# Kernel tuning notes

Hardware: AMD Instinct MI355X
Metric: run time of the kernel (lower is better)

The kernel has to match this reference:

```python
"""One inference step (prompt group + sample group) of a hybrid gated-parallel decoder trunk.

Per layer (post-norm, DeepNorm residual scaling, adaLN conditioning on c):
  x <- LN1(alpha*x + 0.5*g1*SwiGLU_1(x*(1+s1)+b1))            (macaron half-step FFN)
  u  = x*(1+s2)+b2
  x <- LN2(alpha*x + g2*W_out(sig(gA)*P_A(RG-LRU branch) + sig(gB)*P_B(chunk-gMLP branch)))
  x <- LN3(alpha*x + 0.5*g3*SwiGLU_2(x*(1+s3)+b3))            (macaron half-step FFN)
The two token mixers read the same modulated input u through ONE combined input projection
whose columns are split into [rnn_x | rnn_gate | gmlp_u | gmlp_v | gate_A | gate_B].

Inputs:
  x_prompt   (BATCH, SEQ, D_MODEL)          positions 0..SEQ-1
  x_sample   (DEC_BATCH, DEC_SEQ, D_MODEL)  positions PAST_LEN..PAST_LEN+DEC_SEQ-1
  state_conv (DEPTH, DEC_BATCH, CONV_W-1, D_RNN)  last 3 conv-input rows of the RG-LRU branch
  state_h    (DEPTH, DEC_BATCH, D_RNN)            RG-LRU hidden state after PAST_LEN tokens
  c_prompt   (BATCH, D_MODEL), c_sample (DEC_BATCH, D_MODEL)  conditioning vectors
  weights (leading DEPTH axis).
Outputs (tuple):
  y_prompt        (BATCH, SEQ, D_MODEL)
  y_sample        (DEC_BATCH, DEC_SEQ, D_MODEL)
  new_conv_prompt (DEPTH, BATCH, CONV_W-1, D_RNN)
  new_h_prompt    (DEPTH, BATCH, D_RNN)
  new_conv_sample (DEPTH, DEC_BATCH, CONV_W-1, D_RNN)
  new_h_sample    (DEPTH, DEC_BATCH, D_RNN)
  new_v_sample    (DEPTH, DEC_BATCH, DEC_SEQ, D_GMLP)  normalised v rows of the new chunk
"""
import jax, jax.numpy as jnp
from jax import lax

D_MODEL = 2048
BATCH = 4
SEQ = 2048
DEPTH = 1
DEC_BATCH = 128
DEC_SEQ = 4

D_RNN = D_MODEL // 2
RNN_BLOCKS = 16
RNN_BW = D_RNN // RNN_BLOCKS
CONV_W = 4
LRU_C = 8.0
D_GMLP = D_MODEL // 2
CHUNK = 128
GMLP_GROUPS = 8
GMLP_GW = D_GMLP // GMLP_GROUPS
D_FF = 5632
ALPHA = (2.0 * DEPTH) ** 0.25
BETA = (8.0 * DEPTH) ** -0.25
LN_EPS = 1e-5
N_MOD = 9
IN_COLS = 2 * D_RNN + 2 * D_GMLP + 2 * D_MODEL


def layer_norm(x, g, b):
    xf = x.astype(jnp.float32)
    mu = jnp.mean(xf, axis=-1, keepdims=True)
    var = jnp.mean(jnp.square(xf - mu), axis=-1, keepdims=True)
    y = (xf - mu) * lax.rsqrt(var + LN_EPS)
    return (y * g.astype(jnp.float32) + b.astype(jnp.float32)).astype(x.dtype)


def swiglu(u, w_gu, w_down):
    gv = u @ w_gu
    g, v = jnp.split(gv, 2, axis=-1)
    return (jax.nn.silu(g) * v) @ w_down


def causal_conv(xpad, w, b):
    T = xpad.shape[1] - CONV_W + 1
    out = b
    for k in range(CONV_W):
        out = out + xpad[:, k:k + T] * w[k]
    return out


def rg_lru(x, h0, wa, ba, wx, bx, lam, reset_first):
    B, T, _ = x.shape
    f32 = jnp.float32
    xf = x.astype(f32)
    xb = xf.reshape(B, T, RNN_BLOCKS, RNN_BW)
    r = jax.nn.sigmoid(jnp.einsum('btnd,nde->btne', xb, wa.astype(f32)).reshape(B, T, D_RNN) + ba.astype(f32))
    i = jax.nn.sigmoid(jnp.einsum('btnd,nde->btne', xb, wx.astype(f32)).reshape(B, T, D_RNN) + bx.astype(f32))
    log_a = -LRU_C * r * jax.nn.softplus(-lam.astype(f32))
    a = jnp.exp(log_a)
    mult = jnp.sqrt(-jnp.expm1(2.0 * log_a))
    if reset_first:
        mult = jnp.where((jnp.arange(T) == 0)[None, :, None], 1.0, mult)
    bt = mult * i * xf

    def step(h, ab):
        a_t, b_t = ab
        h = a_t * h + b_t
        return h, h

    hT, ys = lax.scan(step, h0.astype(f32), (jnp.swapaxes(a, 0, 1), jnp.swapaxes(bt, 0, 1)))
    return jnp.swapaxes(ys, 0, 1), hT


def chunk_spatial_mix(v, w_s, b_s):
    B, T, _ = v.shape
    n = min(T, CHUNK)
    mask = jnp.tril(jnp.ones((n, n), dtype=bool))
    w = jnp.where(mask[None], w_s[:, :n, :n], 0.0)
    vb = v.reshape(B, T // n, n, GMLP_GROUPS, GMLP_GW)
    s = jnp.einsum('gts,bcsgd->bctgd', w, vb) + jnp.transpose(b_s[:, :n])[None, None, :, :, None]
    return s.reshape(B, T, D_GMLP)


def token_mixing(u, conv_buf, h0, reset_first, p):
    proj = u @ p['w_in']
    o1 = D_RNN
    o2 = o1 + D_RNN
    o3 = o2 + D_GMLP
    o4 = o3 + D_GMLP
    o5 = o4 + D_MODEL
    xr, gr, gu, gv, ga, gb = (proj[..., :o1], proj[..., o1:o2], proj[..., o2:o3],
                              proj[..., o3:o4], proj[..., o4:o5], proj[..., o5:])
    xpad = jnp.concatenate([conv_buf.astype(xr.dtype), xr], axis=1)
    new_buf = xpad[:, -(CONV_W - 1):]
    xc = causal_conv(xpad, p['conv_w'], p['conv_b'])
    y_lru, hT = rg_lru(xc, h0, p['lru_wa'], p['lru_ba'], p['lru_wx'], p['lru_bx'], p['lru_lambda'], reset_first)
    y_a = (y_lru.astype(u.dtype) * jax.nn.gelu(gr)) @ p['w_pa']
    vn = layer_norm(gv, p['gmlp_ln_g'], p['gmlp_ln_b'])
    s = chunk_spatial_mix(vn, p['gmlp_ws'], p['gmlp_bs'])
    y_b = (gu * s) @ p['w_pb']
    m = jax.nn.sigmoid(ga) * y_a + jax.nn.sigmoid(gb) * y_b
    return m @ p['w_out'], new_buf, hT.astype(u.dtype), vn


def decoder_layer(x, c, conv_buf, h0, reset_first, p):
    mod = jax.nn.silu(c) @ p['w_ada'] + p['b_ada']
    mod = mod.reshape(c.shape[0], 1, N_MOD, D_MODEL)
    sh1, sc1, g1, sh2, sc2, g2, sh3, sc3, g3 = [mod[:, :, k] for k in range(N_MOD)]
    ln_g, ln_b = p['ln_g'], p['ln_b']
    u = x * (1.0 + sc1) + sh1
    x = layer_norm(ALPHA * x + 0.5 * g1 * swiglu(u, p['ffn1_w_gu'], p['ffn1_w_down']), ln_g[0], ln_b[0])
    u = x * (1.0 + sc2) + sh2
    mix, new_buf, hT, vn = token_mixing(u, conv_buf, h0, reset_first, p)
    x = layer_norm(ALPHA * x + g2 * mix, ln_g[1], ln_b[1])
    u = x * (1.0 + sc3) + sh3
    x = layer_norm(ALPHA * x + 0.5 * g3 * swiglu(u, p['ffn2_w_gu'], p['ffn2_w_down']), ln_g[2], ln_b[2])
    return x, new_buf, hT, vn


def setup_inputs(seed: int = 0) -> dict:
    key = jax.random.key(seed)
    ks = jax.random.split(key, 32)
    f32 = jnp.float32
    L = DEPTH

    def nrm(k, shape, scale):
        return jax.random.normal(k, shape, f32) * scale

    a8 = jax.random.uniform(ks[20], (L, D_RNN), f32, 0.9, 0.999)
    a = a8 ** (1.0 / LRU_C)
    lam = jnp.log(a) - jnp.log1p(-a)
    return {
        'x_prompt': nrm(ks[0], (BATCH, SEQ, D_MODEL), 1.0),
        'x_sample': nrm(ks[1], (DEC_BATCH, DEC_SEQ, D_MODEL), 1.0),
        'state_conv': nrm(ks[2], (L, DEC_BATCH, CONV_W - 1, D_RNN), 1.0),
        'state_h': nrm(ks[3], (L, DEC_BATCH, D_RNN), 0.5),
        'c_prompt': nrm(ks[4], (BATCH, D_MODEL), 1.0),
        'c_sample': nrm(ks[5], (DEC_BATCH, D_MODEL), 1.0),
        'w_ada': nrm(ks[6], (L, D_MODEL, N_MOD * D_MODEL), 0.5 * D_MODEL ** -0.5),
        'b_ada': nrm(ks[7], (L, N_MOD * D_MODEL), 0.02),
        'ffn1_w_gu': nrm(ks[8], (L, D_MODEL, 2 * D_FF), D_MODEL ** -0.5),
        'ffn1_w_down': nrm(ks[9], (L, D_FF, D_MODEL), BETA * D_FF ** -0.5),
        'ffn2_w_gu': nrm(ks[10], (L, D_MODEL, 2 * D_FF), D_MODEL ** -0.5),
        'ffn2_w_down': nrm(ks[11], (L, D_FF, D_MODEL), BETA * D_FF ** -0.5),
        'w_in': nrm(ks[12], (L, D_MODEL, IN_COLS), D_MODEL ** -0.5),
        'conv_w': nrm(ks[13], (L, CONV_W, D_RNN), CONV_W ** -0.5),
        'conv_b': nrm(ks[14], (L, D_RNN), 0.02),
        'lru_wa': nrm(ks[15], (L, RNN_BLOCKS, RNN_BW, RNN_BW), RNN_BW ** -0.5),
        'lru_ba': nrm(ks[16], (L, D_RNN), 0.02),
        'lru_wx': nrm(ks[17], (L, RNN_BLOCKS, RNN_BW, RNN_BW), RNN_BW ** -0.5),
        'lru_bx': nrm(ks[18], (L, D_RNN), 0.02),
        'lru_lambda': lam,
        'gmlp_ln_g': 1.0 + nrm(ks[21], (L, D_GMLP), 0.02),
        'gmlp_ln_b': nrm(ks[22], (L, D_GMLP), 0.02),
        'gmlp_ws': nrm(ks[23], (L, GMLP_GROUPS, CHUNK, CHUNK), CHUNK ** -0.5),
        'gmlp_bs': 1.0 + nrm(ks[24], (L, GMLP_GROUPS, CHUNK), 0.1),
        'w_pa': nrm(ks[25], (L, D_RNN, D_MODEL), D_RNN ** -0.5),
        'w_pb': nrm(ks[26], (L, D_GMLP, D_MODEL), D_GMLP ** -0.5),
        'w_out': nrm(ks[27], (L, D_MODEL, D_MODEL), BETA * D_MODEL ** -0.5),
        'ln_g': 1.0 + nrm(ks[28], (L, 3, D_MODEL), 0.02),
        'ln_b': nrm(ks[29], (L, 3, D_MODEL), 0.02),
    }


def reference(x_prompt, x_sample, state_conv, state_h, c_prompt, c_sample,
              w_ada, b_ada, ffn1_w_gu, ffn1_w_down, ffn2_w_gu, ffn2_w_down,
              w_in, conv_w, conv_b, lru_wa, lru_ba, lru_wx, lru_bx, lru_lambda,
              gmlp_ln_g, gmlp_ln_b, gmlp_ws, gmlp_bs, w_pa, w_pb, w_out, ln_g, ln_b):
    yp, ys = x_prompt, x_sample
    bp = x_prompt.shape[0]
    conv_p, h_p, conv_s, h_s, v_s = [], [], [], [], []
    for l in range(DEPTH):
        p = {
            'w_ada': w_ada[l], 'b_ada': b_ada[l],
            'ffn1_w_gu': ffn1_w_gu[l], 'ffn1_w_down': ffn1_w_down[l],
            'ffn2_w_gu': ffn2_w_gu[l], 'ffn2_w_down': ffn2_w_down[l],
            'w_in': w_in[l], 'conv_w': conv_w[l], 'conv_b': conv_b[l],
            'lru_wa': lru_wa[l], 'lru_ba': lru_ba[l], 'lru_wx': lru_wx[l], 'lru_bx': lru_bx[l],
            'lru_lambda': lru_lambda[l],
            'gmlp_ln_g': gmlp_ln_g[l], 'gmlp_ln_b': gmlp_ln_b[l],
            'gmlp_ws': gmlp_ws[l], 'gmlp_bs': gmlp_bs[l],
            'w_pa': w_pa[l], 'w_pb': w_pb[l], 'w_out': w_out[l],
            'ln_g': ln_g[l], 'ln_b': ln_b[l],
        }
        zero_buf = jnp.zeros((bp, CONV_W - 1, D_RNN), x_prompt.dtype)
        zero_h = jnp.zeros((bp, D_RNN), jnp.float32)
        yp, cbp, hbp, _ = decoder_layer(yp, c_prompt, zero_buf, zero_h, True, p)
        ys, cbs, hbs, vns = decoder_layer(ys, c_sample, state_conv[l], state_h[l], False, p)
        conv_p.append(cbp)
        h_p.append(hbp)
        conv_s.append(cbs)
        h_s.append(hbs)
        v_s.append(vns)
    return (yp, ys, jnp.stack(conv_p), jnp.stack(h_p), jnp.stack(conv_s), jnp.stack(h_s), jnp.stack(v_s))
```

## Files before the change

kernel.hip:

```cpp
#include <hip/hip_runtime.h>
#include <hip/hip_cooperative_groups.h>
#include <cstdio>
#include <cstdint>
namespace cg = cooperative_groups;

#define REPEAT_PH -1
#ifndef ONE_LAUNCH
#define ONE_LAUNCH 1
#endif

#define LAS __attribute__((address_space(3)))
typedef unsigned short bf16_t;
typedef short bf16x8 __attribute__((ext_vector_type(8)));
typedef float f32x4 __attribute__((ext_vector_type(4)));
typedef float f32x2 __attribute__((ext_vector_type(2)));
typedef unsigned u32x4 __attribute__((ext_vector_type(4)));
typedef unsigned u32x2 __attribute__((ext_vector_type(2)));

constexpr int DM = 2048, NP = 8192, NS = 512, MR = NP + NS, DFF = 5632, DR = 1024, INC = 8192, NMOD = 9 * DM;
constexpr int SEQ = 2048, NSEG = 32, SEGL = 64;
constexpr float ALPHA = 1.189207115002721f;
constexpr float LN_EPS = 1e-5f;
constexpr int NWAVES = 8;

constexpr size_t MiB = 1u << 20;
constexpr size_t OFF_W1GU = 1 * MiB, OFF_W1D = 45 * MiB, OFF_W2GU = 67 * MiB, OFF_W2D = 111 * MiB, OFF_WIN = 133 * MiB, OFF_WPAB = 165 * MiB, OFF_WOUT = 173 * MiB;
constexpr size_t OFF_WLRU = 181 * MiB, OFF_SC = 182 * MiB, OFF_MOD = 183 * MiB, OFF_U = 201 * MiB, OFF_YAB = 235 * MiB, OFF_X = 269 * MiB, OFF_HP = 337 * MiB, OFF_WADA = 473 * MiB;
constexpr size_t OFF_HL = OFF_WADA, OFF_PP = OFF_WADA + 32 * MiB, OFF_SEG = OFF_WADA + 64 * MiB, WS_END = 545 * MiB;

constexpr size_t O_Y = 0, O_CP = 17825792, O_HP = 17838080, O_CS = 17842176, O_HS = 18235392, O_VS = 18366464;

constexpr int LDS_BYTES = 131072 + 1024 + 64;

__device__ __forceinline__ unsigned f2bf(float f) { unsigned u = __builtin_bit_cast(unsigned, f); return (u + 0x7fffu + ((u >> 16) & 1u)) >> 16; }
__device__ __forceinline__ unsigned pk2(float lo, float hi) { return f2bf(lo) | (f2bf(hi) << 16); }
__device__ __forceinline__ float bflo(unsigned w) { return __builtin_bit_cast(float, w << 16); }
__device__ __forceinline__ float bfhi(unsigned w) { return __builtin_bit_cast(float, w & 0xffff0000u); }
__device__ __forceinline__ float bf2f(bf16_t b) { return __builtin_bit_cast(float, ((unsigned)b) << 16); }
__device__ __forceinline__ float wave_sum(float v) {
#pragma unroll
    for (int o = 1; o < 64; o <<= 1) v += __shfl_xor(v, o);
    return v;
}
__device__ __forceinline__ float sigmoid_fast(float x) { return __builtin_amdgcn_rcpf(1.0f + __expf(-x)); }
__device__ __forceinline__ float gelu_tanh(float x) { const float z = 0.7978845608028654f * (x + 0.044715f * x * x * x); return x * sigmoid_fast(2.0f * z); }
__device__ __forceinline__ int modrow(int r) { return r < NP ? (r >> 11) : 4 + ((r - NP) >> 2); }
#define LDS_WAIT() asm volatile("s_waitcnt lgkmcnt(0)" ::: "memory")

namespace pg8 {
constexpr int BM = 256, BK = 64, HALF = 128, HTB = HALF * BK * 2, STAGE_BYTES = 8 * HTB, NXCD = 8, WGM = 8;
__host__ __device__ __forceinline__ int lds_byte(int r, int c) { const int st = (r >> 4) * 2 + (c >> 5), rr = r & 15, cc = c & 31, ob = rr * 64 + cc * 2; return st * 1024 + (ob ^ (((ob >> 9) & 1) << 5)); }
__host__ __device__ __forceinline__ void stage_rc(int b, int& R, int& C) { const int st = b / 1024, sb = b % 1024, swz = sb ^ (((sb >> 9) & 1) << 5); R = (st >> 1) * 16 + swz / 64; C = (st & 1) * 32 + (swz % 64) / 2; }
__host__ __device__ __forceinline__ int perm32(int rho) { const int n = rho >> 4, i = rho & 15; return 8 * (i >> 2) + 4 * n + (i & 3); }

struct Unit { const char* a; const char* b; int nt, pm, pn, ks; };
struct Gemm { int lda, ldb; };

struct TileSched {
    const char* A; const char* Bt; size_t tA, tB;
    int nM, nN, nt, nwg, G, c, s_pm0, s_nM, s_splits, s_nt;
    __device__ void init(const bf16_t* A_, const bf16_t* Bt_, int lda, int ldb, int M, int N, int K, int G_, int c_) {
        A = (const char*)A_; Bt = (const char*)Bt_; tA = (size_t)BM * lda * 2; tB = (size_t)BM * ldb * 2; nM = M / BM; nN = N / BM; nt = K / BK; nwg = nM * nN; G = G_; c = c_; s_pm0 = 0; s_nM = 0; s_splits = 0; s_nt = 0; }
    __device__ bool next(int i, Unit& u) const {
        long L = (long)i * G + c;
        if (L < nwg) {
            int wgid = (int)L; { const int q = nwg / NXCD, r = nwg % NXCD, xcd = wgid % NXCD, off = wgid / NXCD; wgid = (xcd < r ? xcd * (q + 1) : r * (q + 1) + (xcd - r) * q) + off; }
            const int nig = WGM * nN, gid = wgid / nig, fm = gid * WGM, gsz = (nM - fm) < WGM ? (nM - fm) : WGM;
            u.pm = fm + ((wgid % nig) % gsz); u.pn = (wgid % nig) / gsz; u.nt = nt; u.ks = -1;
            u.a = A + (size_t)u.pm * tA; u.b = Bt + (size_t)u.pn * tB; return true; }
        L -= nwg; const int per = s_nM * nN;
        if (L >= (long)per * s_splits) return false;
        const int ks = (int)L / per, rem = (int)L % per;
        u.pm = s_pm0 + rem % s_nM; u.pn = rem / s_nM; u.nt = s_nt; u.ks = ks;
        u.a = A + (size_t)u.pm * tA + (size_t)ks * s_nt * (BK * 2); u.b = Bt + (size_t)u.pn * tB + (size_t)ks * s_nt * (BK * 2); return true;
    }
};

__device__ __forceinline__ unsigned cvt_pk_bf16(float lo, float hi) { unsigned r; asm volatile("v_cvt_pk_bf16_f32 %0, %1, %2" : "=v"(r) : "v"(lo), "v"(hi)); return r; }

struct EpiF32 {
    static constexpr bool PERM = false, HAS_MID = false;
    float* C; int ldc; const float* bias;
    __device__ __forceinline__ void mid(f32x4 (&acc)[2][2][4][2], const Unit& u, int wr, int wc, int fr, int fq) const {}
    __device__ __forceinline__ void operator()(const f32x4 (&acc)[2][2][4][2], const Unit& u, int wr, int wc, int fr, int fq) const {
        const int row0 = u.pm * BM + wr * 64 + fr, col0 = u.pn * BM + wc * 32 + 4 * fq;
        f32x4 bv[2][2];
#pragma unroll
        for (int bj = 0; bj < 2; ++bj)
#pragma unroll
            for (int n = 0; n < 2; ++n) bv[bj][n] = *(const f32x4*)(bias + col0 + bj * HALF + n * 16);
#pragma unroll
        for (int ai = 0; ai < 2; ++ai)
#pragma unroll
            for (int m = 0; m < 4; ++m) { float* rowp = C + (size_t)(row0 + ai * HALF + m * 16) * ldc + col0;
#pragma unroll
                for (int bj = 0; bj < 2; ++bj)
#pragma unroll
                    for (int n = 0; n < 2; ++n) *(f32x4*)(rowp + bj * HALF + n * 16) = acc[ai][bj][m][n] + bv[bj][n]; }
    }
};
struct EpiBf16 {
    static constexpr bool PERM = true, HAS_MID = false;
    bf16_t* O; int ldc;
    __device__ __forceinline__ void mid(f32x4 (&acc)[2][2][4][2], const Unit& u, int wr, int wc, int fr, int fq) const {}
    __device__ __forceinline__ void operator()(const f32x4 (&acc)[2][2][4][2], const Unit& u, int wr, int wc, int fr, int fq) const {
        const int row0 = u.pm * BM + wr * 64 + fr, col0 = u.pn * BM + wc * 32 + 8 * fq;
#pragma unroll
        for (int ai = 0; ai < 2; ++ai)
#pragma unroll
            for (int m = 0; m < 4; ++m) { bf16_t* rowp = O + (size_t)(row0 + ai * HALF + m * 16) * ldc + col0;
#pragma unroll
                for (int bj = 0; bj < 2; ++bj) { const f32x4 v0 = acc[ai][bj][m][0], v1 = acc[ai][bj][m][1];
                    u32x4 w; w.x = cvt_pk_bf16(v0[0], v0[1]); w.y = cvt_pk_bf16(v0[2], v0[3]); w.z = cvt_pk_bf16(v1[0], v1[1]); w.w = cvt_pk_bf16(v1[2], v1[3]);
                    *(u32x4*)(rowp + bj * HALF) = w; } }
    }
};
struct EpiSwiglu {
    static constexpr bool PERM = true, HAS_MID = false;
    bf16_t* H;
    __device__ __forceinline__ void mid(f32x4 (&acc)[2][2][4][2], const Unit& u, int wr, int wc, int fr, int fq) const {}
    __device__ __forceinline__ void operator()(const f32x4 (&acc)[2][2][4][2], const Unit& u, int wr, int wc, int fr, int fq) const {
        const int row0 = u.pm * BM + wr * 64 + fr, col0 = u.pn * HALF + wc * 32 + 8 * fq;
#pragma unroll
        for (int ai = 0; ai < 2; ++ai)
#pragma unroll
            for (int m = 0; m < 4; ++m) { bf16_t* rowp = H + (size_t)(row0 + ai * HALF + m * 16) * DFF + col0;
                float o[8];
#pragma unroll
                for (int n = 0; n < 2; ++n)
#pragma unroll
                    for (int j = 0; j < 4; ++j) { const float g = acc[ai][0][m][n][j], v = acc[ai][1][m][n][j]; o[n * 4 + j] = g * sigmoid_fast(g) * v; }
                u32x4 w; w.x = cvt_pk_bf16(o[0], o[1]); w.y = cvt_pk_bf16(o[2], o[3]); w.z = cvt_pk_bf16(o[4], o[5]); w.w = cvt_pk_bf16(o[6], o[7]);
                *(u32x4*)rowp = w; }
    }
};
struct EpiResid {
    static constexpr bool PERM = false, HAS_MID = false;
    const float* xp; const float* xs; float* X; const float* MOD; int gk; float coef; float* PART;
    __device__ __forceinline__ void mid(f32x4 (&acc)[2][2][4][2], const Unit& u, int wr, int wc, int fr, int fq) const {}
    __device__ __forceinline__ void operator()(const f32x4 (&acc)[2][2][4][2], const Unit& u, int wr, int wc, int fr, int fq) const {
        const int row0 = u.pm * BM + wr * 64 + fr, col0 = u.pn * BM + wc * 32 + 4 * fq;
        if (u.ks >= 0) {
#pragma unroll
            for (int ai = 0; ai < 2; ++ai)
#pragma unroll
                for (int m = 0; m < 4; ++m) { float* orow = PART + ((size_t)u.ks * NS + (row0 + ai * HALF + m * 16 - NP)) * DM + col0;
#pragma unroll
                    for (int bj = 0; bj < 2; ++bj)
#pragma unroll
                        for (int n = 0; n < 2; ++n) *(f32x4*)(orow + bj * HALF + n * 16) = acc[ai][bj][m][n]; }
            return; }
        const bool samp = u.pm >= NP / BM;
        f32x4 gv[2][2];
        if (!samp) { const float* md = MOD + (size_t)(u.pm >> 3) * NMOD + gk * DM + col0;
#pragma unroll
            for (int bj = 0; bj < 2; ++bj)
#pragma unroll
                for (int n = 0; n < 2; ++n) gv[bj][n] = *(const f32x4*)(md + bj * HALF + n * 16) * coef; }
#pragma unroll
        for (int ai = 0; ai < 2; ++ai)
#pragma unroll
            for (int m = 0; m < 4; ++m) { const int row = row0 + ai * HALF + m * 16;
                const float* xrow = (samp ? xs + (size_t)(row - NP) * DM : xp + (size_t)row * DM) + col0;
                if (samp) { const float* md = MOD + (size_t)(4 + ((row - NP) >> 2)) * NMOD + gk * DM + col0;
#pragma unroll
                    for (int bj = 0; bj < 2; ++bj)
#pragma unroll
// ... 149 lines not shown
__device__ __forceinline__ XcdBarrier xcd_barrier_post(unsigned* bar, volatile LAS unsigned* st) {
    XcdBarrier b; b.bar = bar; b.x = xb_xcc_id(); b.st = st;
    if (threadIdx.x == 0) (void)xb_add(&bar[XB_XCNT(b.x)], 1u);
    return b;
}
__device__ __forceinline__ void xcd_barrier_complete(unsigned* bar, unsigned x, unsigned& nloc, unsigned& nx) {
    const unsigned G = gridDim.x * gridDim.y * gridDim.z;
    unsigned sum, cnt, mine, sp = 0u;
    for (;;) {
        sum = 0u; cnt = 0u; mine = 0u;
#pragma unroll
        for (unsigned j = 0; j < 16; ++j) { const unsigned c = xb_ld(&bar[XB_XCNT(j)]); sum += c; cnt += (c > 0u) ? 1u : 0u; mine = (j == x) ? c : mine; }
        if (sum == G) break;
        __builtin_amdgcn_s_sleep(1);
        if ((++sp & 255u) == 0u) { if (xb_ld(&bar[XB_TMO])) break; if (sp > XB_SPIN_CAP) { atomicAdd(&bar[XB_TMO], 1u); break; } }
    }
    nloc = mine > 0u ? mine : 1u; nx = cnt > 0u ? cnt : 1u;
}
__device__ __forceinline__ void xcd_barrier(const XcdBarrier& b) {
    asm volatile("s_waitcnt vmcnt(0)" ::: "memory");
    __syncthreads();
    if (threadIdx.x == 0) {
        unsigned* bar = b.bar;
        __builtin_amdgcn_s_waitcnt(0);
        unsigned nloc = b.st[0], nx = b.st[1];
        if (nloc == 0u) { xcd_barrier_complete(bar, b.x, nloc, nx); b.st[0] = nloc; b.st[1] = nx; }
        const unsigned old = xb_add(&bar[XB_XSUB(b.x)], 1u);
        const unsigned gen = old / nloc;
        if (old + 1u == (gen + 1u) * nloc) {
            __builtin_amdgcn_fence(__ATOMIC_RELEASE, "agent");
            asm volatile("s_waitcnt vmcnt(0)" ::: "memory");
            const unsigned og = xb_add(&bar[XB_TOP], 1u);
            const unsigned tg = og / nx;
            if (og + 1u == (tg + 1u) * nx) xb_add(&bar[XB_TOPGEN], 1u);
            else XB_SPIN(xb_ld(&bar[XB_TOPGEN]) == tg, bar);
            __builtin_amdgcn_fence(__ATOMIC_ACQUIRE, "agent");
            xb_add(&bar[XB_XGEN(b.x)], 1u);
            asm volatile("s_waitcnt vmcnt(0)" ::: "memory");
        } else {
            XB_SPIN(xb_ld(&bar[XB_XGEN(b.x)]) == gen, bar);
            __builtin_amdgcn_fence(__ATOMIC_ACQUIRE, "agent");
            asm volatile("s_waitcnt vmcnt(0)" ::: "memory");
        }
    }
    __syncthreads();
}

struct Args { const float* in[29]; float* out; unsigned char* ws; int ph_lo, ph_hi; };
enum { I_XP = 0, I_XS, I_SCONV, I_SH, I_CP, I_CS, I_WADA, I_BADA, I_F1GU, I_F1D, I_F2GU, I_F2D, I_WIN, I_CONVW, I_CONVB, I_LWA, I_LBA, I_LWX, I_LBX, I_LAM, I_GLNG, I_GLNB, I_GWS, I_GBS, I_WPA, I_WPB, I_WOUT, I_LNG, I_LNB };
constexpr int NPHASE = 15;

__device__ __forceinline__ void transpose_item(const float* W, int N, bf16_t* WT, int ldd, int koff, int mode, LAS float* scr, int item, int lane) {
    const int nblk = N / 32, kb = item / nblk, nb = item % nblk, k0 = 64 * kb, n0 = 32 * nb;
#pragma unroll 8
    for (int i = 0; i < 32; ++i) { const int kk = 2 * i + (lane >> 5); scr[kk * 33 + (lane & 31)] = W[(size_t)(k0 + kk) * N + n0 + (lane & 31)]; }
    LDS_WAIT(); asm volatile("" ::: "memory");
    int d0 = n0;
    if (mode == 1) { const int half = n0 >= DFF ? 1 : 0, jj = n0 - half * DFF; d0 = 256 * (jj >> 7) + 128 * half + (jj & 127); }
    const int c = lane & 7;
#pragma unroll
    for (int j = 0; j < 4; ++j) { const int n = (lane >> 3) + 8 * j; const LAS float* s = scr + (8 * c) * 33 + n;
        u32x4 o; o.x = pk2(s[0 * 33], s[1 * 33]); o.y = pk2(s[2 * 33], s[3 * 33]); o.z = pk2(s[4 * 33], s[5 * 33]); o.w = pk2(s[6 * 33], s[7 * 33]);
        *(u32x4*)(WT + (size_t)(d0 + n) * ldd + koff + k0 + 8 * c) = o; }
    LDS_WAIT(); asm volatile("" ::: "memory");
}


template <int MODE> __device__ __forceinline__ void lru_item(const Args& args, const bf16_t* PROJ, const bf16_t* WLRU, bf16_t* YAB, float* SEGA, float* SEGH, float* out, LAS unsigned char* wl, int it, int lane) {
    const int n = it & 15, e = lane, ch = n * 64 + e, fr = lane & 15, fq = lane >> 4;
    int b = 0, seg = 0, row0, b0 = 0;
    if (MODE == 2) { b0 = (it >> 4) * 4; row0 = NP + b0 * 4; } else { const int idx = it >> 4; b = idx >> 5; seg = idx & 31; row0 = b * SEQ + seg * SEGL; }
    LAS bf16_t* XA = (LAS bf16_t*)wl; LAS float* PR = (LAS float*)(wl + 2304); LAS float* PI = (LAS float*)(wl + 6400);
    bf16x8 wfa[4][2], wfx[4][2];
#pragma unroll
    for (int et = 0; et < 4; ++et)
#pragma unroll
        for (int kc = 0; kc < 2; ++kc) { wfa[et][kc] = *(const bf16x8*)(WLRU + ((size_t)(n * 64 + 16 * et + fr)) * 64 + 32 * kc + 8 * fq); wfx[et][kc] = *(const bf16x8*)(WLRU + ((size_t)((16 + n) * 64 + 16 * et + fr)) * 64 + 32 * kc + 8 * fq); }
    const float cw0 = args.in[I_CONVW][ch], cw1 = args.in[I_CONVW][DR + ch], cw2 = args.in[I_CONVW][2 * DR + ch], cw3 = args.in[I_CONVW][3 * DR + ch], cbv = args.in[I_CONVB][ch];
    const float ba = args.in[I_LBA][ch], bxv = args.in[I_LBX][ch];
    const float sp8 = -8.0f * log1pf(expf(-args.in[I_LAM][ch]));
    float x1 = 0.f, x2 = 0.f, x3 = 0.f, h = 0.f, P = 1.f;
    if (MODE != 2 && seg > 0) { x1 = bf2f(PROJ[(size_t)(row0 - 1) * INC + ch]); x2 = bf2f(PROJ[(size_t)(row0 - 2) * INC + ch]); x3 = bf2f(PROJ[(size_t)(row0 - 3) * INC + ch]); }
    if (MODE == 1) {
        for (int s0 = 0; s0 < seg; s0 += 8) { float av[8], hv[8];
#pragma unroll
            for (int j = 0; j < 8; ++j) { const int s = s0 + j < seg ? s0 + j : seg - 1; av[j] = SEGA[(size_t)(b * NSEG + s) * DR + ch]; hv[j] = SEGH[(size_t)(b * NSEG + s) * DR + ch]; }
#pragma unroll
            for (int j = 0; j < 8; ++j) if (s0 + j < seg) h = av[j] * h + hv[j]; }
    }
    constexpr int NTILE = MODE == 2 ? 1 : 4;
    bf16_t xn[16], gn[16];
#pragma unroll
    for (int t = 0; t < 16; ++t) { const size_t row = (size_t)(row0 + t); xn[t] = PROJ[row * INC + ch]; if (MODE != 0) gn[t] = PROJ[row * INC + DR + ch]; }
    for (int tile = 0; tile < NTILE; ++tile) {
        float xv[16], grv[16], xc[16];
#pragma unroll
        for (int t = 0; t < 16; ++t) { xv[t] = bf2f(xn[t]); if (MODE != 0) grv[t] = bf2f(gn[t]); }
        if (tile + 1 < NTILE) {
#pragma unroll
            for (int t = 0; t < 16; ++t) { const size_t row = (size_t)(row0 + (tile + 1) * 16 + t); xn[t] = PROJ[row * INC + ch]; if (MODE != 0) gn[t] = PROJ[row * INC + DR + ch]; } }
#pragma unroll
        for (int t = 0; t < 16; ++t) {
            if (MODE == 2 && (t & 3) == 0) { const size_t bg = (size_t)(b0 + tile * 4 + (t >> 2)); x3 = args.in[I_SCONV][(bg * 3 + 0) * DR + ch]; x2 = args.in[I_SCONV][(bg * 3 + 1) * DR + ch]; x1 = args.in[I_SCONV][(bg * 3 + 2) * DR + ch]; }
            xc[t] = cbv + cw0 * x3 + cw1 * x2 + cw2 * x1 + cw3 * xv[t];
            x3 = x2; x2 = x1; x1 = xv[t];
            XA[t * 72 + e] = (bf16_t)f2bf(xc[t]); }
        LDS_WAIT();
        bf16x8 yf[2];
// ... 85 lines not shown
        }
        if constexpr (KIND == 4) {
            const int Kd = ph == 10 ? DM : DFF;
            pg8::Gemm g{Kd, Kd}; pg8::TileSched S; S.init(ph == 10 ? U : HP, ph == 4 ? W1D : (ph == 10 ? WOUT : W2D), Kd, Kd, NP, DM, Kd, G, bx);
            S.s_pm0 = NP / 256; S.s_nM = NS / 256; S.s_splits = ph == 10 ? 8 : 11; S.s_nt = ph == 10 ? 4 : 8;
            pg8::EpiResid E{ph == 4 ? args.in[I_XP] : X, ph == 4 ? args.in[I_XS] : X + (size_t)NP * DM, X, MOD, ph == 4 ? 2 : (ph == 10 ? 5 : 8), ph == 10 ? 1.0f : 0.5f, (float*)(ws + OFF_WADA)};
            pg8::gemm_phase<pg8::EpiResid, pg8::TileSched>(lds, g, S, E);
        }
        if constexpr (KIND == 5) {
            const int li = ph == 5 ? 0 : (ph == 11 ? 1 : 2);
            const float* lg = args.in[I_LNG] + li * DM; const float* lb = args.in[I_LNB] + li * DM;
            float* dst = ph == 14 ? out + O_Y : X;
            f32x4 lgv[8], lbv[8], nx[8];
#pragma unroll
            for (int j = 0; j < 8; ++j) { lgv[j] = *(const f32x4*)(lg + lane * 4 + 256 * j); lbv[j] = *(const f32x4*)(lb + lane * 4 + 256 * j); }
            int r = gw;
            if (r < NP) {
#pragma unroll
                for (int j = 0; j < 8; ++j) nx[j] = *(const f32x4*)(X + (size_t)r * DM + lane * 4 + 256 * j); }
            for (; r < MR; r += NGW) {
                f32x4 v[8]; float s = 0.f;
                if (r < NP) {
#pragma unroll
                    for (int j = 0; j < 8; ++j) v[j] = nx[j];
                } else {
                    const float* xsrc = li == 0 ? args.in[I_XS] + (size_t)(r - NP) * DM : X + (size_t)r * DM;
                    const float* gt = MOD + (size_t)modrow(r) * NMOD + (3 * li + 2) * DM; const float coef = li == 1 ? 1.0f : 0.5f;
                    const float* pt = (const float*)(ws + OFF_WADA) + (size_t)(r - NP) * DM;
#define SUMSLABS(NSL) _Pragma("unroll") for (int j = 0; j < 8; ++j) { const int c = lane * 4 + 256 * j; f32x4 a = *(const f32x4*)(pt + c); \
                        _Pragma("unroll") for (int k = 1; k < NSL; ++k) a += *(const f32x4*)(pt + (size_t)k * NS * DM + c); \
                        v[j] = *(const f32x4*)(xsrc + c) * ALPHA + *(const f32x4*)(gt + c) * coef * a; }
                    if (li == 1) { SUMSLABS(8) } else { SUMSLABS(11) }
#undef SUMSLABS
                }
                const int rn = r + NGW;
                if (rn < NP) {
#pragma unroll
                    for (int j = 0; j < 8; ++j) nx[j] = *(const f32x4*)(X + (size_t)rn * DM + lane * 4 + 256 * j); }
#pragma unroll
                for (int j = 0; j < 8; ++j) s += (v[j][0] + v[j][1]) + (v[j][2] + v[j][3]);
                const float mean = wave_sum(s) * (1.0f / DM); float q = 0.f;
#pragma unroll
                for (int j = 0; j < 8; ++j) { v[j] = v[j] - mean; q += (v[j][0] * v[j][0] + v[j][1] * v[j][1]) + (v[j][2] * v[j][2] + v[j][3] * v[j][3]); }
                const float rstd = 1.0f / sqrtf(wave_sum(q) * (1.0f / DM) + LN_EPS);
                const float* md = MOD + (size_t)modrow(r) * NMOD + (3 * (li + 1)) * DM;
#pragma unroll
                for (int j = 0; j < 8; ++j) { const int c = lane * 4 + 256 * j; const f32x4 y = v[j] * rstd * lgv[j] + lbv[j];
                    *(f32x4*)(dst + (size_t)r * DM + c) = y;
                    if (ph != 14) { const f32x4 sh = *(const f32x4*)(md + c), sc = *(const f32x4*)(md + DM + c); const f32x4 u = y * (1.0f + sc) + sh; u32x2 w; w.x = pk2(u[0], u[1]); w.y = pk2(u[2], u[3]); *(u32x2*)(U + (size_t)r * DM + c) = w; } }
            }
        }
        if constexpr (KIND == 6) {
            pg8::Gemm g{DM, DM}; pg8::TileSched S; S.init(U, WIN, DM, DM, MR, INC, DM, G, bx);
            pg8::EpiBf16 E{HP, INC};
            pg8::gemm_phase<pg8::EpiBf16, pg8::TileSched>(lds, g, S, E);
        }
        if constexpr (KIND == 7) {
            const bf16_t* PROJ = HP; const bf16_t* WLRU = (const bf16_t*)(ws + OFF_WLRU);
            for (int it = gw; it < 2048; it += NGW) lru_item<0>(args, PROJ, WLRU, YAB, SEGA, SEGH, out, lds + wave * 10496, it, lane);
            for (int it = (gw * 4) % NGW + (gw * 4) / NGW; it < 512; it += NGW) lru_item<2>(args, PROJ, WLRU, YAB, SEGA, SEGH, out, lds + wave * 10496, it, lane);
            __syncthreads();
            {
                LAS bf16_t* VN = (LAS bf16_t*)lds;
                LAS bf16_t* WT = (LAS bf16_t*)(lds + 34816);
                LAS float* st = (LAS float*)(lds + 69632);
                const float* lg = args.in[I_GLNG]; const float* lb = args.in[I_GLNB];
                const int fr = lane & 15, fq = lane >> 4;
                int g_loaded = -1;
                for (int it = bx; it < 512; it += G) {
                    const int g = it & 7, pc = it >> 3, b = pc >> 4, c = pc & 15, row0 = b * SEQ + c * 128;
                    __syncthreads();
                    if (g != g_loaded) { g_loaded = g;
                        for (int i = tid; i < 128 * 32; i += 512) { const int t = i >> 5, s4 = (i & 31) * 4; const f32x4 w = *(const f32x4*)(args.in[I_GWS] + (size_t)g * 16384 + t * 128 + s4);
                            u32x2 o; o.x = pk2(s4 + 0 <= t ? w[0] : 0.f, s4 + 1 <= t ? w[1] : 0.f); o.y = pk2(s4 + 2 <= t ? w[2] : 0.f, s4 + 3 <= t ? w[3] : 0.f); *(LAS u32x2*)(WT + t * 136 + s4) = o; } }
                    for (int k0 = 0; k0 < 16; k0 += 8) { u32x4 p0[8], p1[8];
#pragma unroll
                        for (int k = 0; k < 8; ++k) { const bf16_t* gvp = PROJ + (size_t)(row0 + wave * 16 + k0 + k) * INC + 3072; p0[k] = *(const u32x4*)(gvp + lane * 8); p1[k] = *(const u32x4*)(gvp + 512 + lane * 8); }
                        float s[8], q[8];
#pragma unroll
                        for (int k = 0; k < 8; ++k) { s[k] = 0.f; q[k] = 0.f;
#pragma unroll
                            for (int j = 0; j < 4; ++j) { const float a0 = bflo(p0[k][j]), a1 = bfhi(p0[k][j]), a2 = bflo(p1[k][j]), a3 = bfhi(p1[k][j]); s[k] += (a0 + a1) + (a2 + a3); q[k] += (a0 * a0 + a1 * a1) + (a2 * a2 + a3 * a3); } }
#pragma unroll
                        for (int o = 1; o < 64; o <<= 1) {
#pragma unroll
                            for (int k = 0; k < 8; ++k) { s[k] += __shfl_xor(s[k], o); q[k] += __shfl_xor(q[k], o); } }
#pragma unroll
                        for (int k = 0; k < 8; ++k) { const int tt = wave * 16 + k0 + k; const float mean = s[k] * (1.0f / DR), var = fmaxf(q[k] * (1.0f / DR) - mean * mean, 0.f);
                            if (lane == 0) { st[tt * 2] = mean; st[tt * 2 + 1] = 1.0f / sqrtf(var + LN_EPS); } } }
                    __syncthreads();
#pragma unroll
                    for (int i = 0; i < 4; ++i) { const int task = tid + 512 * i, s = task >> 4, dc = task & 15, chn = g * 128 + dc * 8;
                        const u32x4 p = *(const u32x4*)(PROJ + (size_t)(row0 + s) * INC + 3072 + chn); const float mean = st[s * 2], rstd = st[s * 2 + 1];
                        const f32x4 g0 = *(const f32x4*)(lg + chn), g1 = *(const f32x4*)(lg + chn + 4), b0v = *(const f32x4*)(lb + chn), b1v = *(const f32x4*)(lb + chn + 4);
                        u32x4 o; o.x = pk2((bflo(p[0]) - mean) * rstd * g0[0] + b0v[0], (bfhi(p[0]) - mean) * rstd * g0[1] + b0v[1]); o.y = pk2((bflo(p[1]) - mean) * rstd * g0[2] + b0v[2], (bfhi(p[1]) - mean) * rstd * g0[3] + b0v[3]);
                        o.z = pk2((bflo(p[2]) - mean) * rstd * g1[0] + b1v[0], (bfhi(p[2]) - mean) * rstd * g1[1] + b1v[1]); o.w = pk2((bflo(p[3]) - mean) * rstd * g1[2] + b1v[2], (bfhi(p[3]) - mean) * rstd * g1[3] + b1v[3]);
                        *(LAS u32x4*)(VN + s * 136 + dc * 8) = o; }
                    __syncthreads();
                    bf16x8 vf[4];
#pragma unroll
                    for (int kc = 0; kc < 4; ++kc) { short tmp[8];
#pragma unroll
                        for (int j = 0; j < 8; ++j) tmp[j] = (short)VN[(32 * kc + 8 * fq + j) * 136 + 16 * wave + fr];
                        vf[kc] = (bf16x8){tmp[0], tmp[1], tmp[2], tmp[3], tmp[4], tmp[5], tmp[6], tmp[7]}; }
#pragma unroll
                    for (int tt = 0; tt < 8; ++tt) { f32x4 acc = (f32x4){0.f, 0.f, 0.f, 0.f};
#pragma unroll
                        for (int kc = 0; kc <= (16 * tt + 15) / 32; ++kc) { const bf16x8 wf = *(const LAS bf16x8*)(WT + (16 * tt + fr) * 136 + 32 * kc + 8 * fq); acc = __builtin_amdgcn_mfma_f32_16x16x32_bf16(vf[kc], wf, acc, 0, 0, 0); }
                        const int t = 16 * tt + fr, col = g * 128 + 16 * wave + 4 * fq; const size_t row = (size_t)(row0 + t);
                        const float bsv = args.in[I_GBS][g * 128 + t]; const u32x2 gu = *(const u32x2*)(PROJ + row * INC + 2048 + col);
                        u32x2 o; o.x = pk2(bflo(gu.x) * (acc[0] + bsv), bfhi(gu.x) * (acc[1] + bsv)); o.y = pk2(bflo(gu.y) * (acc[2] + bsv), bfhi(gu.y) * (acc[3] + bsv));
                        *(u32x2*)(YAB + row * DM + DR + col) = o; }
                }
            }
            for (int bg = gw; bg < 128; bg += NGW) {
                float vnv[4][16];
#pragma unroll
                for (int t = 0; t < 4; ++t) { const bf16_t* gvp = PROJ + (size_t)(NP + bg * 4 + t) * INC + 3072;
                    const u32x4 p0 = *(const u32x4*)(gvp + lane * 8), p1 = *(const u32x4*)(gvp + 512 + lane * 8);
#pragma unroll
                    for (int q = 0; q < 4; ++q) { vnv[t][2 * q] = bflo(p0[q]); vnv[t][2 * q + 1] = bfhi(p0[q]); vnv[t][8 + 2 * q] = bflo(p1[q]); vnv[t][8 + 2 * q + 1] = bfhi(p1[q]); }
                    float s = 0.f;
#pragma unroll
                    for (int q = 0; q < 16; ++q) s += vnv[t][q];
                    const float mean = wave_sum(s) * (1.0f / DR); float qq = 0.f;
#pragma unroll
                    for (int q = 0; q < 16; ++q) { const float d = vnv[t][q] - mean; qq += d * d; }
                    const float rstd = 1.0f / sqrtf(wave_sum(qq) * (1.0f / DR) + LN_EPS);
#pragma unroll
                    for (int q = 0; q < 16; ++q) { const int chn = (q >> 3) * 512 + lane * 8 + (q & 7); vnv[t][q] = (vnv[t][q] - mean) * rstd * args.in[I_GLNG][chn] + args.in[I_GLNB][chn]; }
                    float* vo = out + O_VS + (size_t)(bg * 4 + t) * DR;
#pragma unroll
                    for (int j = 0; j < 2; ++j) { *(f32x4*)(vo + j * 512 + lane * 8) = (f32x4){vnv[t][j * 8 + 0], vnv[t][j * 8 + 1], vnv[t][j * 8 + 2], vnv[t][j * 8 + 3]};
                        *(f32x4*)(vo + j * 512 + lane * 8 + 4) = (f32x4){vnv[t][j * 8 + 4], vnv[t][j * 8 + 5], vnv[t][j * 8 + 6], vnv[t][j * 8 + 7]}; }
                }
#pragma unroll
                for (int j = 0; j < 2; ++j) { const int g = (lane >> 4) + 4 * j; const float* wg = args.in[I_GWS] + (size_t)g * 16384; const float* bsg = args.in[I_GBS] + g * 128;
#pragma unroll
                    for (int t = 0; t < 4; ++t) { const size_t row = (size_t)NP + bg * 4 + t; const u32x4 gu = *(const u32x4*)(PROJ + row * INC + 2048 + j * 512 + lane * 8); float o[8];
#pragma unroll
                        for (int q = 0; q < 8; ++q) { float acc = bsg[t];
#pragma unroll
                            for (int s = 0; s < 4; ++s) if (s <= t) acc += wg[t * 128 + s] * vnv[s][j * 8 + q];
                            const float guv = (q & 1) ? bfhi(gu[q >> 1]) : bflo(gu[q >> 1]); o[q] = guv * acc; }
                        u32x4 w; w.x = pk2(o[0], o[1]); w.y = pk2(o[2], o[3]); w.z = pk2(o[4], o[5]); w.w = pk2(o[6], o[7]);
                        *(u32x4*)(YAB + row * DM + DR + j * 512 + lane * 8) = w; } }
            }
        }
        if constexpr (KIND == 8) {
            const bf16_t* PROJ = HP; const bf16_t* WLRU = (const bf16_t*)(ws + OFF_WLRU);
            for (int it = gw; it < 2048; it += NGW) lru_item<1>(args, PROJ, WLRU, YAB, SEGA, SEGH, out, lds + wave * 10496, it, lane);
        }
        if constexpr (KIND == 9) {
            pg8::Gemm g{DM, DM}; pg8::TileSched S; S.init(YAB, WPAB, DM, DM, MR, DM, DM, G, bx);
            pg8::EpiMerge E{HP, U};
            pg8::gemm_phase<pg8::EpiMerge, pg8::TileSched>(lds, g, S, E);
        }
}

__global__ void __launch_bounds__(NWAVES * 64, 2) fwd(Args args) {
    extern __shared__ __attribute__((aligned(16))) unsigned char lds_raw[];
    LAS unsigned char* lds = (LAS unsigned char*)lds_raw;
    cg::grid_group grid = cg::this_grid();
    if (args.ph_hi > 1000) grid.sync();
    volatile LAS unsigned* bst = (volatile LAS unsigned*)(lds + 131072 + 1024);
    if (threadIdx.x < 16) bst[threadIdx.x] = 0u;
    __syncthreads();
    XcdBarrier bar = xcd_barrier_post((unsigned*)args.ws, bst);
    for (int ph_ = args.ph_lo; ph_ < args.ph_hi + (REPEAT_PH >= 0 ? 1 : 0); ++ph_) {
        const int ph = (REPEAT_PH >= 0 && ph_ > REPEAT_PH) ? ph_ - 1 : ph_;
        switch (ph) {
        case 0: phase_body<0>(args, ph, lds); break;
        case 1: phase_body<1>(args, ph, lds); break;
        case 2: phase_body<2>(args, ph, lds); break;
        case 3: case 12: phase_body<3>(args, ph, lds); break;
        case 4: case 10: case 13: phase_body<4>(args, ph, lds); break;
        case 5: case 11: case 14: phase_body<5>(args, ph, lds); break;
        case 6: phase_body<6>(args, ph, lds); break;
        case 7: phase_body<7>(args, ph, lds); break;
        case 8: phase_body<8>(args, ph, lds); break;
        case 9: phase_body<9>(args, ph, lds); break;
// ... 42 lines not shown
```

Baseline: 2.011 ms.

## Fuse gMLP v-row LayerNorm statistics into input-projection GEMM epilogue

The bf16 epilogue of the combined input projection now computes per-row partial sums and sums of squares for the gmlp_v column tiles (pn 12..15). It writes them to a new workspace stats buffer, so the chunk-gMLP phase no longer re-reads the full v rows to compute mean and variance. The stats are combined from 16 partials, and variance is computed as E[x^2]-mean^2 in fp32, which is less numerically robust than the old two-pass form and uses fp32 accumulators rather than the stored bf16 values. Two smaller changes ride along: the weight transpose loads all 32 values into registers before writing LDS, and the sample-group loop walks its wave indices in reverse order.

```diff
diff --git a/kernel.hip b/kernel.hip
--- a/kernel.hip
+++ b/kernel.hip
@@ -26,6 +26,7 @@
 constexpr size_t MiB = 1u << 20;
 constexpr size_t OFF_W1GU = 1 * MiB, OFF_W1D = 45 * MiB, OFF_W2GU = 67 * MiB, OFF_W2D = 111 * MiB, OFF_WIN = 133 * MiB, OFF_WPAB = 165 * MiB, OFF_WOUT = 173 * MiB;
 constexpr size_t OFF_WLRU = 181 * MiB, OFF_SC = 182 * MiB, OFF_MOD = 183 * MiB, OFF_U = 201 * MiB, OFF_YAB = 235 * MiB, OFF_X = 269 * MiB, OFF_HP = 337 * MiB, OFF_WADA = 473 * MiB;
+constexpr size_t OFF_STP = OFF_WADA + 66 * MiB;
 constexpr size_t OFF_HL = OFF_WADA, OFF_PP = OFF_WADA + 32 * MiB, OFF_SEG = OFF_WADA + 64 * MiB, WS_END = 545 * MiB;
 
 constexpr size_t O_Y = 0, O_CP = 17825792, O_HP = 17838080, O_CS = 17842176, O_HS = 18235392, O_VS = 18366464;
@@ -101,7 +102,7 @@
 };
 struct EpiBf16 {
     static constexpr bool PERM = true, HAS_MID = false;
-    bf16_t* O; int ldc;
+    bf16_t* O; int ldc; f32x2* STP;
     __device__ __forceinline__ void mid(f32x4 (&acc)[2][2][4][2], const Unit& u, int wr, int wc, int fr, int fq) const {}
     __device__ __forceinline__ void operator()(const f32x4 (&acc)[2][2][4][2], const Unit& u, int wr, int wc, int fr, int fq) const {
         const int row0 = u.pm * BM + wr * 64 + fr, col0 = u.pn * BM + wc * 32 + 8 * fq;
@@ -113,6 +114,17 @@
                 for (int bj = 0; bj < 2; ++bj) { const f32x4 v0 = acc[ai][bj][m][0], v1 = acc[ai][bj][m][1];
                     u32x4 w; w.x = cvt_pk_bf16(v0[0], v0[1]); w.y = cvt_pk_bf16(v0[2], v0[3]); w.z = cvt_pk_bf16(v1[0], v1[1]); w.w = cvt_pk_bf16(v1[2], v1[3]);
                     *(u32x4*)(rowp + bj * HALF) = w; } }
+        if (u.pn >= 12 && u.pn < 16) {
+#pragma unroll
+            for (int ai = 0; ai < 2; ++ai)
+#pragma unroll
+                for (int m = 0; m < 4; ++m) { float s = 0.f, q = 0.f;
+#pragma unroll
+                    for (int bj = 0; bj < 2; ++bj)
+#pragma unroll
+                        for (int n = 0; n < 2; ++n) { const f32x4 v = acc[ai][bj][m][n]; s += (v[0] + v[1]) + (v[2] + v[3]); q += (v[0] * v[0] + v[1] * v[1]) + (v[2] * v[2] + v[3] * v[3]); }
+                    s += __shfl_xor(s, 16); q += __shfl_xor(q, 16); s += __shfl_xor(s, 32); q += __shfl_xor(q, 32);
+                    if (fq == 0) STP[(size_t)(row0 + ai * HALF + m * 16) * 16 + (u.pn - 12) * 4 + wc] = (f32x2){s, q}; } }
     }
 };
 struct EpiSwiglu {
@@ -368,8 +380,11 @@
 
 __device__ __forceinline__ void transpose_item(const float* W, int N, bf16_t* WT, int ldd, int koff, int mode, LAS float* scr, int item, int lane) {
     const int nblk = N / 32, kb = item / nblk, nb = item % nblk, k0 = 64 * kb, n0 = 32 * nb;
-#pragma unroll 8
-    for (int i = 0; i < 32; ++i) { const int kk = 2 * i + (lane >> 5); scr[kk * 33 + (lane & 31)] = W[(size_t)(k0 + kk) * N + n0 + (lane & 31)]; }
+    float tv[32];
+#pragma unroll
+    for (int i = 0; i < 32; ++i) tv[i] = W[(size_t)(k0 + 2 * i + (lane >> 5)) * N + n0 + (lane & 31)];
+#pragma unroll
+    for (int i = 0; i < 32; ++i) scr[(2 * i + (lane >> 5)) * 33 + (lane & 31)] = tv[i];
     LDS_WAIT(); asm volatile("" ::: "memory");
     int d0 = n0;
     if (mode == 1) { const int half = n0 >= DFF ? 1 : 0, jj = n0 - half * DFF; d0 = 256 * (jj >> 7) + 128 * half + (jj & 127); }
@@ -561,7 +576,7 @@
         }
         if constexpr (KIND == 6) {
             pg8::Gemm g{DM, DM}; pg8::TileSched S; S.init(U, WIN, DM, DM, MR, INC, DM, G, bx);
-            pg8::EpiBf16 E{HP, INC};
+            pg8::EpiBf16 E{HP, INC, (f32x2*)(ws + OFF_STP)};
             pg8::gemm_phase<pg8::EpiBf16, pg8::TileSched>(lds, g, S, E);
         }
         if constexpr (KIND == 7) {
@@ -582,21 +597,11 @@
                     if (g != g_loaded) { g_loaded = g;
                         for (int i = tid; i < 128 * 32; i += 512) { const int t = i >> 5, s4 = (i & 31) * 4; const f32x4 w = *(const f32x4*)(args.in[I_GWS] + (size_t)g * 16384 + t * 128 + s4);
                             u32x2 o; o.x = pk2(s4 + 0 <= t ? w[0] : 0.f, s4 + 1 <= t ? w[1] : 0.f); o.y = pk2(s4 + 2 <= t ? w[2] : 0.f, s4 + 3 <= t ? w[3] : 0.f); *(LAS u32x2*)(WT + t * 136 + s4) = o; } }
-                    for (int k0 = 0; k0 < 16; k0 += 8) { u32x4 p0[8], p1[8];
-#pragma unroll
-                        for (int k = 0; k < 8; ++k) { const bf16_t* gvp = PROJ + (size_t)(row0 + wave * 16 + k0 + k) * INC + 3072; p0[k] = *(const u32x4*)(gvp + lane * 8); p1[k] = *(const u32x4*)(gvp + 512 + lane * 8); }
-                        float s[8], q[8];
-#pragma unroll
-                        for (int k = 0; k < 8; ++k) { s[k] = 0.f; q[k] = 0.f;
-#pragma unroll
-                            for (int j = 0; j < 4; ++j) { const float a0 = bflo(p0[k][j]), a1 = bfhi(p0[k][j]), a2 = bflo(p1[k][j]), a3 = bfhi(p1[k][j]); s[k] += (a0 + a1) + (a2 + a3); q[k] += (a0 * a0 + a1 * a1) + (a2 * a2 + a3 * a3); } }
-#pragma unroll
-                        for (int o = 1; o < 64; o <<= 1) {
-#pragma unroll
-                            for (int k = 0; k < 8; ++k) { s[k] += __shfl_xor(s[k], o); q[k] += __shfl_xor(q[k], o); } }
-#pragma unroll
-                        for (int k = 0; k < 8; ++k) { const int tt = wave * 16 + k0 + k; const float mean = s[k] * (1.0f / DR), var = fmaxf(q[k] * (1.0f / DR) - mean * mean, 0.f);
-                            if (lane == 0) { st[tt * 2] = mean; st[tt * 2 + 1] = 1.0f / sqrtf(var + LN_EPS); } } }
+                    if (tid < 128) { const f32x4* sp = (const f32x4*)((const f32x2*)(ws + OFF_STP) + (size_t)(row0 + tid) * 16); float s = 0.f, q = 0.f;
+#pragma unroll
+                        for (int j = 0; j < 8; ++j) { const f32x4 v = sp[j]; s += v[0] + v[2]; q += v[1] + v[3]; }
+                        const float mean = s * (1.0f / DR), var = fmaxf(q * (1.0f / DR) - mean * mean, 0.f);
+                        st[tid * 2] = mean; st[tid * 2 + 1] = 1.0f / sqrtf(var + LN_EPS); }
                     __syncthreads();
 #pragma unroll
                     for (int i = 0; i < 4; ++i) { const int task = tid + 512 * i, s = task >> 4, dc = task & 15, chn = g * 128 + dc * 8;
@@ -622,20 +627,17 @@
                         *(u32x2*)(YAB + row * DM + DR + col) = o; }
                 }
             }
-            for (int bg = gw; bg < 128; bg += NGW) {
+            for (int bg = NGW - 1 - gw; bg < 128; bg += NGW) {
                 float vnv[4][16];
 #pragma unroll
                 for (int t = 0; t < 4; ++t) { const bf16_t* gvp = PROJ + (size_t)(NP + bg * 4 + t) * INC + 3072;
                     const u32x4 p0 = *(const u32x4*)(gvp + lane * 8), p1 = *(const u32x4*)(gvp + 512 + lane * 8);
 #pragma unroll
                     for (int q = 0; q < 4; ++q) { vnv[t][2 * q] = bflo(p0[q]); vnv[t][2 * q + 1] = bfhi(p0[q]); vnv[t][8 + 2 * q] = bflo(p1[q]); vnv[t][8 + 2 * q + 1] = bfhi(p1[q]); }
-                    float s = 0.f;
-#pragma unroll
-                    for (int q = 0; q < 16; ++q) s += vnv[t][q];
-                    const float mean = wave_sum(s) * (1.0f / DR); float qq = 0.f;
-#pragma unroll
-                    for (int q = 0; q < 16; ++q) { const float d = vnv[t][q] - mean; qq += d * d; }
-                    const float rstd = 1.0f / sqrtf(wave_sum(qq) * (1.0f / DR) + LN_EPS);
+                    float s = 0.f, qq = 0.f; { const f32x4* sp = (const f32x4*)((const f32x2*)(ws + OFF_STP) + (size_t)(NP + bg * 4 + t) * 16);
+#pragma unroll
+                        for (int j = 0; j < 8; ++j) { const f32x4 v = sp[j]; s += v[0] + v[2]; qq += v[1] + v[3]; } }
+                    const float mean = s * (1.0f / DR), rstd = 1.0f / sqrtf(fmaxf(qq * (1.0f / DR) - mean * mean, 0.f) + LN_EPS);
 #pragma unroll
                     for (int q = 0; q < 16; ++q) { const int chn = (q >> 3) * 512 + lane * 8 + (q & 7); vnv[t][q] = (vnv[t][q] - mean) * rstd * args.in[I_GLNG][chn] + args.in[I_GLNB][chn]; }
                     float* vo = out + O_VS + (size_t)(bg * 4 + t) * DR;
```

Result: no change. 1.982 ms (-1.4%).
